# Performance work log

Measured on AMD Instinct MI355X. Metric: run time of the kernel, lower is better.

The kernel has to match this reference:

```python
import jax, jax.numpy as jnp
from jax import lax

D_MODEL = 2048
BATCH = 4
SEQ = 2048
DEPTH = 2

CTX_LEN = 256
GRID_W = 64
MLA_HEADS = 6
MLA_Q_RANK = 512
MLA_KV_RANK = 512
MLA_NOPE = 128
MLA_ROPE = 64
MLA_V = 128
MLA_QK = MLA_NOPE + MLA_ROPE
MLA_OUT = MLA_HEADS * MLA_V
CONV_DIM = 512
CONV_WIDTH = 3
NA_HEADS = 6
NA_HEAD_DIM = 128
NA_DIM = NA_HEADS * NA_HEAD_DIM
NA_WIN_R = 8
NA_WIN_C = 16
MIX_DIM = MLA_OUT + CONV_DIM + NA_DIM
OFF_MLA_Q = 0
OFF_MLA_KV = OFF_MLA_Q + MLA_Q_RANK
OFF_CONV_B = OFF_MLA_KV + MLA_KV_RANK + MLA_ROPE
OFF_CONV_C = OFF_CONV_B + CONV_DIM
OFF_CONV_H = OFF_CONV_C + CONV_DIM
OFF_NA_Q = OFF_CONV_H + CONV_DIM
OFF_NA_K = OFF_NA_Q + NA_DIM
OFF_NA_V = OFF_NA_K + NA_DIM
IN_DIM = OFF_NA_V + NA_DIM
D_FF = -(-8 * D_MODEL // (3 * 256)) * 256
ROPE_THETA = 10000.0
LN_EPS = 1e-6
RMS_EPS = 1e-6
Q_BLOCK = 128
ADA_SCALE = 0.5
DEEPNORM_ALPHA = (2 * DEPTH) ** 0.25
DEEPNORM_BETA = (8 * DEPTH) ** -0.25


def layer_norm(x, g, b):
    xf = x.astype(jnp.float32)
    mu = jnp.mean(xf, axis=-1, keepdims=True)
    var = jnp.mean(jnp.square(xf - mu), axis=-1, keepdims=True)
    return ((xf - mu) * lax.rsqrt(var + LN_EPS) * g + b).astype(x.dtype)


def rms_norm(x, g):
    xf = x.astype(jnp.float32)
    return (xf * lax.rsqrt(jnp.mean(xf * xf, axis=-1, keepdims=True) + RMS_EPS) * g).astype(x.dtype)


def modulate(x, shift, scale):
    return x * (1 + scale) + shift


def heads(z, lo, n_heads, d):
    return z[..., lo:lo + n_heads * d].reshape(*z.shape[:-1], n_heads, d)


def axial_rope_tables(n_tokens, dtype):
    t = jnp.arange(n_tokens)
    row = (t // GRID_W).astype(jnp.float32)
    col = (t % GRID_W).astype(jnp.float32)
    n_freq = MLA_ROPE // 4
    inv = ROPE_THETA ** (-jnp.arange(n_freq, dtype=jnp.float32) / n_freq)
    ar = row[:, None] * inv
    ac = col[:, None] * inv
    ang = jnp.concatenate([ar, ar, ac, ac], axis=-1)
    return jnp.cos(ang).astype(dtype), jnp.sin(ang).astype(dtype)


def apply_axial_rope(x, cos, sin):
    a1, a2, b1, b2 = jnp.split(x, 4, axis=-1)
    rot = jnp.concatenate([-a2, a1, -b2, b1], axis=-1)
    return x * cos + rot * sin


def full_attention(q, k, v):
    scale = q.shape[-1] ** -0.5
    s = jnp.einsum('bqhd,bkhd->bhqk', q, k).astype(jnp.float32) * scale
    p = jax.nn.softmax(s, axis=-1).astype(v.dtype)
    return jnp.einsum('bhqk,bkhd->bqhd', p, v)


def blocked_attention(q, k, v):
    B, S, H, d = q.shape
    nb = S // Q_BLOCK
    qb = jnp.moveaxis(q.reshape(B, nb, Q_BLOCK, H, d), 1, 0)
    o = lax.map(lambda qi: full_attention(qi, k, v), qb)
    return jnp.moveaxis(o, 0, 1).reshape(B, S, H, v.shape[-1])


def mla_queries(z, g_q, w_qb):
    cq = rms_norm(z[..., OFF_MLA_Q:OFF_MLA_Q + MLA_Q_RANK], g_q)
    q = (cq @ w_qb).reshape(*z.shape[:-1], MLA_HEADS, MLA_QK)
    return q[..., :MLA_NOPE], q[..., MLA_NOPE:]


def mla_kv(z, g_kv, w_kvb):
    ckv = rms_norm(z[..., OFF_MLA_KV:OFF_MLA_KV + MLA_KV_RANK], g_kv)
    k_rope = z[..., OFF_MLA_KV + MLA_KV_RANK:OFF_CONV_B]
    kv = (ckv @ w_kvb).reshape(*z.shape[:-1], MLA_HEADS, MLA_NOPE + MLA_V)
    return kv[..., :MLA_NOPE], k_rope, kv[..., MLA_NOPE:]


def mla_keys(k_nope, k_rope):
    kr = jnp.broadcast_to(k_rope[..., None, :], k_nope.shape[:-1] + (MLA_ROPE,))
    return jnp.concatenate([k_nope, kr], axis=-1)


def gated_short_conv(z, w):
    gb = z[..., OFF_CONV_B:OFF_CONV_C]
    gc = z[..., OFF_CONV_C:OFF_CONV_H]
    h = z[..., OFF_CONV_H:OFF_NA_Q]
    u = jnp.pad(gc * h, ((0, 0), (1, 1), (0, 0)))
    y = u[:, :-2] * w[0] + u[:, 1:-1] * w[1] + u[:, 2:] * w[2]
    return gb * y


def neighbourhood_attention(q, k, v, k_ctx, v_ctx, rpb):
    B, S, H, d = q.shape
    rows = S // GRID_W
    kr = min(NA_WIN_R, rows)
    scale = d ** -0.5
    qg = q.reshape(B, rows, GRID_W, H, d)
    kg = k.reshape(B, rows, GRID_W, H, d)
    vg = v.reshape(B, rows, GRID_W, H, d)
    r = jnp.arange(rows)
    r0 = jnp.clip(r - kr // 2, 0, rows - kr)
    row_idx = r0[:, None] + jnp.arange(kr)[None, :]
    k_band = kg[:, row_idx]
    v_band = vg[:, row_idx]
    col = jnp.arange(GRID_W)
    c0 = jnp.clip(col - NA_WIN_C // 2, 0, GRID_W - NA_WIN_C)
    in_win = (col[None, :] >= c0[:, None]) & (col[None, :] < c0[:, None] + NA_WIN_C)
    dr = row_idx - r[:, None] + NA_WIN_R - 1
    dc = jnp.clip(col[None, :] - col[:, None], 1 - NA_WIN_C, NA_WIN_C - 1) + NA_WIN_C - 1
    bias = rpb[:, dr[:, None, :, None], dc[None, :, None, :]]
    s_loc = jnp.einsum('brqhd,brikhd->bhrqik', qg, k_band).astype(jnp.float32) * scale + bias.astype(jnp.float32)
    s_loc = jnp.where(in_win[:, None, :], s_loc, -jnp.inf)
    s_ctx = jnp.einsum('brqhd,bmhd->bhrqm', qg, k_ctx).astype(jnp.float32) * scale
    s = jnp.concatenate([s_loc.reshape(B, H, rows, GRID_W, kr * GRID_W), s_ctx], axis=-1)
    p = jax.nn.softmax(s, axis=-1).astype(v.dtype)
    p_loc = p[..., :kr * GRID_W].reshape(B, H, rows, GRID_W, kr, GRID_W)
    p_ctx = p[..., kr * GRID_W:]
    o = (jnp.einsum('bhrqik,brikhd->brqhd', p_loc, v_band)
         + jnp.einsum('bhrqm,bmhd->brqhd', p_ctx, v_ctx))
    return o.reshape(B, S, H, d)


def swiglu(x, w_gate, w_up, w_down):
    return (jax.nn.silu(x @ w_gate) * (x @ w_up)) @ w_down


def setup_inputs(seed: int = 0) -> dict:
    key = jax.random.key(seed)
    ks = jax.random.split(key, 24)
    L = DEPTH

    def nrm(k, shape, s):
        return jax.random.normal(k, shape, jnp.float32) * s

    return {
        'x': nrm(ks[0], (BATCH, SEQ, D_MODEL), 1.0),
        'c': nrm(ks[1], (BATCH, D_MODEL), 1.0),
        'ctx': nrm(ks[2], (BATCH, CTX_LEN, D_MODEL), 1.0),
        'c_ctx': nrm(ks[3], (D_MODEL,), 1.0),
        'ada_w': nrm(ks[4], (L, D_MODEL, 6 * D_MODEL), ADA_SCALE * D_MODEL ** -0.5),
        'ada_b': nrm(ks[5], (L, 6 * D_MODEL), 0.02),
        'w_in': nrm(ks[6], (L, D_MODEL, IN_DIM), D_MODEL ** -0.5),
        'mla_q_norm': 1.0 + nrm(ks[7], (L, MLA_Q_RANK), 0.02),
        'mla_wq_b': nrm(ks[8], (L, MLA_Q_RANK, MLA_HEADS * MLA_QK), MLA_Q_RANK ** -0.5),
        'mla_kv_norm': 1.0 + nrm(ks[9], (L, MLA_KV_RANK), 0.02),
        'mla_wkv_b': nrm(ks[10], (L, MLA_KV_RANK, MLA_HEADS * (MLA_NOPE + MLA_V)), MLA_KV_RANK ** -0.5),
        'conv_w': nrm(ks[11], (L, CONV_WIDTH, CONV_DIM), CONV_WIDTH ** -0.5),
        'na_rpb': nrm(ks[12], (L, NA_HEADS, 2 * NA_WIN_R - 1, 2 * NA_WIN_C - 1), 0.1),
        'w_out': nrm(ks[13], (L, MIX_DIM, D_MODEL), DEEPNORM_BETA * MIX_DIM ** -0.5),
        'ln1_g': 1.0 + nrm(ks[14], (L, D_MODEL), 0.02),
        'ln1_b': nrm(ks[15], (L, D_MODEL), 0.02),
        'ffn_w_gate': nrm(ks[16], (L, D_MODEL, D_FF), D_MODEL ** -0.5),
        'ffn_w_up': nrm(ks[17], (L, D_MODEL, D_FF), D_MODEL ** -0.5),
        'ffn_w_down': nrm(ks[18], (L, D_FF, D_MODEL), DEEPNORM_BETA * D_FF ** -0.5),
        'ln2_g': 1.0 + nrm(ks[19], (L, D_MODEL), 0.02),
        'ln2_b': nrm(ks[20], (L, D_MODEL), 0.02),
    }


def reference(x, c, ctx, c_ctx, ada_w, ada_b, w_in, mla_q_norm, mla_wq_b, mla_kv_norm, mla_wkv_b,
              conv_w, na_rpb, w_out, ln1_g, ln1_b, ffn_w_gate, ffn_w_up, ffn_w_down, ln2_g, ln2_b):
    B, S, _ = x.shape
    cos, sin = axial_rope_tables(S, x.dtype)
    h_ctx = ctx
    for l in range(DEPTH):
        last = l == DEPTH - 1
        sh1, sc1, g1, sh2, sc2, g2 = jnp.split(jax.nn.silu(c) @ ada_w[l] + ada_b[l], 6, axis=-1)
        csh1, csc1, cg1, csh2, csc2, cg2 = jnp.split(jax.nn.silu(c_ctx) @ ada_w[l] + ada_b[l], 6, axis=-1)

        z_lat = modulate(x, sh1[:, None], sc1[:, None]) @ w_in[l]
        z_ctx = modulate(h_ctx, csh1, csc1) @ w_in[l]

        qn, qr = mla_queries(z_lat, mla_q_norm[l], mla_wq_b[l])
        kn, kr, v = mla_kv(z_lat, mla_kv_norm[l], mla_wkv_b[l])
        q_lat = jnp.concatenate([qn, apply_axial_rope(qr, cos[:, None, :], sin[:, None, :])], axis=-1)
        k_lat = mla_keys(kn, apply_axial_rope(kr, cos, sin))
        ckn, ckr, cv = mla_kv(z_ctx, mla_kv_norm[l], mla_wkv_b[l])
        k_ctx = mla_keys(ckn, ckr)
        a_lat = blocked_attention(q_lat, jnp.concatenate([k_ctx, k_lat], axis=1),
                                  jnp.concatenate([cv, v], axis=1))

        conv_lat = gated_short_conv(z_lat, conv_w[l])

        nq = heads(z_lat, OFF_NA_Q, NA_HEADS, NA_HEAD_DIM)
        nk = heads(z_lat, OFF_NA_K, NA_HEADS, NA_HEAD_DIM)
        nv = heads(z_lat, OFF_NA_V, NA_HEADS, NA_HEAD_DIM)
        cnk = heads(z_ctx, OFF_NA_K, NA_HEADS, NA_HEAD_DIM)
        cnv = heads(z_ctx, OFF_NA_V, NA_HEADS, NA_HEAD_DIM)
        n_lat = neighbourhood_attention(nq, nk, nv, cnk, cnv, na_rpb[l])

        mix = jnp.concatenate([a_lat.reshape(B, S, MLA_OUT), conv_lat, n_lat.reshape(B, S, NA_DIM)], axis=-1)
        x_new = layer_norm(DEEPNORM_ALPHA * x + g1[:, None] * (mix @ w_out[l]), ln1_g[l], ln1_b[l])
        ffn = swiglu(modulate(x_new, sh2[:, None], sc2[:, None]), ffn_w_gate[l], ffn_w_up[l], ffn_w_down[l])
        x_new = layer_norm(DEEPNORM_ALPHA * x_new + g2[:, None] * ffn, ln2_g[l], ln2_b[l])

        if not last:
            cqn, cqr = mla_queries(z_ctx, mla_q_norm[l], mla_wq_b[l])
            a_ctx = full_attention(jnp.concatenate([cqn, cqr], axis=-1), k_ctx, cv)
            conv_ctx = gated_short_conv(z_ctx, conv_w[l])
            cnq = heads(z_ctx, OFF_NA_Q, NA_HEADS, NA_HEAD_DIM)
            n_ctx = full_attention(cnq, cnk, cnv)
            M = h_ctx.shape[1]
            mix_c = jnp.concatenate([a_ctx.reshape(B, M, MLA_OUT), conv_ctx, n_ctx.reshape(B, M, NA_DIM)], axis=-1)
            hc = layer_norm(DEEPNORM_ALPHA * h_ctx + cg1 * (mix_c @ w_out[l]), ln1_g[l], ln1_b[l])
            ffn_c = swiglu(modulate(hc, csh2, csc2), ffn_w_gate[l], ffn_w_up[l], ffn_w_down[l])
            h_ctx = layer_norm(DEEPNORM_ALPHA * hc + cg2 * ffn_c, ln2_g[l], ln2_b[l])
        x = x_new
    return x
```

## Files before the change

### kernel.hip

```cpp
#include <hip/hip_runtime.h>
#include <hip/hip_cooperative_groups.h>
#include <cstdio>
#include <cstdint>
namespace cg = cooperative_groups;

#define LAS __attribute__((address_space(3)))
typedef unsigned short bf16_t;
typedef short bf16x8 __attribute__((ext_vector_type(8)));
typedef short s16x4 __attribute__((ext_vector_type(4)));
typedef float f32x4 __attribute__((ext_vector_type(4)));
typedef float f32x16 __attribute__((ext_vector_type(16)));
typedef unsigned u32x4 __attribute__((ext_vector_type(4)));
typedef unsigned u32x2 __attribute__((ext_vector_type(2)));

constexpr int DM = 2048, NBATCH = 4, SEQ = 2048, CTXL = 256, NLAT = NBATCH * SEQ, NCTX = NBATCH * CTXL, MTOT = NLAT + NCTX;
constexpr int INDIM = 4928, ZLD = 5120, QLD = 3072, FF = 5632, MODLD = 6 * DM;
constexpr int ZC_Q = 0, ZC_KV = 512, ZC_CB = 1024, ZC_CC = 1536, ZC_CH = 2048, ZC_NQ = 2560, ZC_NK = 3328, ZC_NV = 4096, ZC_KR = 4864;
constexpr float LOG2E = 1.4426950408889634f;
constexpr float QS_MLA = 0.07216878364870323f * LOG2E;
constexpr float QS_NA = 0.08838834764831845f * LOG2E;
constexpr float DN_ALPHA = 1.4142135623730951f;
constexpr float LN_EPS = 1e-6f, RMS_EPS = 1e-6f;

constexpr size_t MiB = 1u << 20;
constexpr size_t WS_CTL = 0;
constexpr size_t WS_SSQ = 1 * MiB;
constexpr size_t WS_MOD = 2 * MiB;
constexpr size_t WS_W = 3 * MiB;
constexpr size_t W_IN = 0, W_QKV = 20 * MiB, W_O = 23 * MiB, W_GU = 31 * MiB, W_D = 75 * MiB, W_LAYER = 97 * MiB;
constexpr size_t WS_XM = WS_W + 2 * W_LAYER;
constexpr size_t WS_Z = WS_XM + 36 * MiB;
constexpr size_t WS_QKV = WS_Z + 90 * MiB;
constexpr size_t WS_H = WS_Z;
constexpr size_t WS_MIX = WS_QKV + 54 * MiB;
constexpr size_t WS_Y = WS_MIX + 36 * MiB;
constexpr size_t WS_XMID = WS_Y + 72 * MiB;
constexpr size_t WS_X1 = WS_XMID + 72 * MiB;
constexpr size_t WS_END = WS_X1 + 72 * MiB;
static_assert(WS_END <= 768 * MiB, "d_ws map");

constexpr int LDS_BYTES = 147456;
constexpr int JOB_OFF = 140 * 1024;

__device__ __forceinline__ unsigned cvt_pk_bf16(float lo, float hi) {
    typedef float f32x2_t __attribute__((ext_vector_type(2))); typedef __bf16 bf16x2_t __attribute__((ext_vector_type(2)));
    f32x2_t v = {lo, hi}; bf16x2_t b = __builtin_convertvector(v, bf16x2_t); return __builtin_bit_cast(unsigned, b);
}
__device__ __forceinline__ float bflo(unsigned w) { return __uint_as_float(w << 16); }
__device__ __forceinline__ float bfhi(unsigned w) { return __uint_as_float(w & 0xffff0000u); }
__device__ __forceinline__ u32x4 pack8(const f32x4 a, const f32x4 b) { u32x4 w; w.x = cvt_pk_bf16(a[0], a[1]); w.y = cvt_pk_bf16(a[2], a[3]); w.z = cvt_pk_bf16(b[0], b[1]); w.w = cvt_pk_bf16(b[2], b[3]); return w; }
__device__ __forceinline__ float wave_sum(float v) {
#pragma unroll
    for (int o = 1; o < 64; o <<= 1) v += __shfl_xor(v, o);
    return v;
}
#define LDS_WAIT() asm volatile("s_waitcnt lgkmcnt(0)" ::: "memory")

__device__ __forceinline__ void rope8(f32x4& v0, f32x4& v1, int fq, float pos) {
    const float sgn = (fq < 2) ? -1.f : 1.f;
    const int ib = 8 * (fq & 1);
#pragma unroll
    for (int e = 0; e < 4; ++e) {
        const float p0 = __shfl_xor(v0[e], 32), p1 = __shfl_xor(v1[e], 32);
        const float a0 = pos * __builtin_amdgcn_exp2f(-(float)(ib + e) * 0.8304820237218406f);
        const float a1 = pos * __builtin_amdgcn_exp2f(-(float)(ib + 4 + e) * 0.8304820237218406f);
        const float c0 = __cosf(a0), s0 = __sinf(a0), c1 = __cosf(a1), s1 = __sinf(a1);
        v0[e] = v0[e] * c0 + sgn * p0 * s0; v1[e] = v1[e] * c1 + sgn * p1 * s1;
    }
}

namespace pg8 {
constexpr int BM = 256, BK = 64, HALF = 128, HTB = HALF * BK * 2, STAGE_BYTES = 8 * HTB, NXCD = 8, WGM = 8;
__host__ __device__ __forceinline__ int lds_byte(int r, int c) { const int st = (r >> 4) * 2 + (c >> 5), rr = r & 15, cc = c & 31, ob = rr * 64 + cc * 2; return st * 1024 + (ob ^ (((ob >> 9) & 1) << 5)); }
__host__ __device__ __forceinline__ void stage_rc(int b, int& R, int& C) { const int st = b / 1024, sb = b % 1024, swz = sb ^ (((sb >> 9) & 1) << 5); R = (st >> 1) * 16 + swz / 64; C = (st & 1) * 32 + (swz % 64) / 2; }
__host__ __device__ __forceinline__ int perm32(int rho) { const int n = rho >> 4, i = rho & 15; return 8 * (i >> 2) + 4 * n + (i & 3); }
struct Unit { int pm, pn; };
struct Gemm { const bf16_t* A; const bf16_t* Bt; int lda, ldb, K; int split_pn, split_off; };
struct StaticOrder {
    int nM, nN, nwg, G, c;
    __device__ void init(int nM_, int nN_, int G_, int c_) { nM = nM_; nN = nN_; nwg = nM * nN; G = G_; c = c_; }
    __device__ bool next(int i, Unit& u) const {
        const long L = (long)i * G + c; if (L >= nwg) return false;
        int wgid = (int)L; { const int q = nwg / NXCD, r = nwg % NXCD, xcd = wgid % NXCD, off = wgid / NXCD; wgid = (xcd < r ? xcd * (q + 1) : r * (q + 1) + (xcd - r) * q) + off; }
        const int nig = WGM * nN, gid = wgid / nig, fm = gid * WGM, gsz = (nM - fm) < WGM ? (nM - fm) : WGM;
        u.pm = fm + ((wgid % nig) % gsz); u.pn = (wgid % nig) / gsz; return true;
    }
};
template <class Epi>
__device__ __forceinline__ void gemm_phase(LAS unsigned char* lds, const Gemm g, const StaticOrder& S, const Epi& E, const int tid) {
    const int wid = __builtin_amdgcn_readfirstlane(tid >> 6), lane = tid & 63, wr = wid >> 2, wc = wid & 3, fr = lane & 15, fq = lane >> 4;
    const int nt = g.K / BK;
    unsigned voffA[2], voffB[2];
#pragma unroll
    for (int i = 0; i < 2; ++i) { int R, C; stage_rc(tid * 16 + i * 8192, R, C); const int Rb = (R & ~31) + perm32(R & 31);
        voffA[i] = (unsigned)(R * g.lda + C) * 2u; voffB[i] = (unsigned)(Rb * g.ldb + C) * 2u; }
    const size_t kstep = (size_t)(BK * 2);
    const size_t hstepA = (size_t)HALF * g.lda * 2, hstepB = (size_t)HALF * g.ldb * 2;
    const size_t tstepA = 2 * hstepA, tstepB = 2 * hstepB;
    const unsigned ldsw = (unsigned)wid * 1024u;
    const int aoff = lds_byte(wr * 64 + fr, fq * 8), boff = lds_byte(wc * 32 + fr, fq * 8);
#define PG8_SA(b, h) (((b) * 2 + (h)) * HTB)
#define PG8_SB(b, h) ((4 + (b) * 2 + (h)) * HTB)
#define PG8_STAGE(bufoff, gbase, voff) do { _Pragma("unroll") for (int _i = 0; _i < 2; ++_i) \
        __builtin_amdgcn_global_load_lds((const unsigned*)((const char*)(gbase) + (voff)[_i]), (LAS unsigned*)(lds + (bufoff) + ldsw + _i * 8192), 16, 0, 0); } while (0)
#define PG8_LDA(dst, b, h) do { _Pragma("unroll") for (int m = 0; m < 4; ++m) _Pragma("unroll") for (int k = 0; k < 2; ++k) dst[m][k] = *(const LAS bf16x8*)(lds + PG8_SA(b, h) + aoff + m * 2048 + k * 1024); } while (0)
#define PG8_LDB(dst, b, h) do { _Pragma("unroll") for (int n = 0; n < 2; ++n) _Pragma("unroll") for (int k = 0; k < 2; ++k) dst[n][k] = *(const LAS bf16x8*)(lds + PG8_SB(b, h) + boff + n * 2048 + k * 1024); } while (0)
#define PG8_MMA(ai, bj, At, Bt) do { __builtin_amdgcn_s_setprio(1); _Pragma("unroll") for (int m = 0; m < 4; ++m) _Pragma("unroll") for (int n = 0; n < 2; ++n) _Pragma("unroll") for (int k = 0; k < 2; ++k) \
        acc[ai][bj][m][n] = __builtin_amdgcn_mfma_f32_16x16x32_bf16(Bt[n][k], At[m][k], acc[ai][bj][m][n], 0, 0, 0); __builtin_amdgcn_s_setprio(0); } while (0)
#define PG8_WAIT_V(n) asm volatile("s_waitcnt vmcnt(" #n ")" ::: "memory")
#define PG8_WAIT_L(n) asm volatile("s_waitcnt lgkmcnt(" #n ")" ::: "memory")
#define PG8_BAR __builtin_amdgcn_s_barrier()
#define PG8_SCHED __builtin_amdgcn_sched_barrier(0)
    Unit cur, nxt; int ui = 0;
    if (!S.next(0, cur)) return;
    f32x4 acc[2][2][4][2];
#pragma unroll
    for (int a = 0; a < 2; ++a)
#pragma unroll
        for (int b = 0; b < 2; ++b)
#pragma unroll
            for (int m = 0; m < 4; ++m)
#pragma unroll
                for (int n = 0; n < 2; ++n) acc[a][b][m][n] = (f32x4){0.f, 0.f, 0.f, 0.f};
    bf16x8 At[4][2], B0[2][2], B1[2][2];
    const char* cA = (const char*)g.A + (size_t)cur.pm * tstepA + (cur.pn >= g.split_pn ? g.split_off : 0); const char* cB = (const char*)g.Bt + (size_t)cur.pn * tstepB;
    PG8_STAGE(PG8_SB(0, 0), cB, voffB); PG8_STAGE(PG8_SB(0, 1), cB + hstepB, voffB); PG8_STAGE(PG8_SA(0, 0), cA, voffA); PG8_STAGE(PG8_SA(0, 1), cA + hstepA, voffA);
    if (wr == 1) PG8_BAR;
    PG8_WAIT_V(2); PG8_BAR;
    PG8_STAGE(PG8_SB(1, 0), cB + kstep, voffB); PG8_STAGE(PG8_SA(1, 0), cA + kstep, voffA); PG8_STAGE(PG8_SB(1, 1), cB + hstepB + kstep, voffB);
    PG8_WAIT_V(6); PG8_BAR;
    for (;;) {
        const bool has_next = S.next(ui + 1, nxt);
        const char* nA = has_next ? (const char*)g.A + (size_t)nxt.pm * tstepA + (nxt.pn >= g.split_pn ? g.split_off : 0) : cA; const char* nB = has_next ? (const char*)g.Bt + (size_t)nxt.pn * tstepB : cB;
        for (int t = 0; t < nt; t += 2) {
            const bool last = (t == nt - 2);
            const char* a1 = cA + (size_t)(t + 1) * kstep;
            const char* a2 = last ? nA : cA + (size_t)(t + 2) * kstep; const char* b2 = last ? nB : cB + (size_t)(t + 2) * kstep;
            const char* a3 = a2 + kstep; const char* b3 = b2 + kstep;
            PG8_LDB(B0, 0, 0); PG8_LDB(B1, 0, 1); PG8_SCHED; PG8_LDA(At, 0, 0); PG8_STAGE(PG8_SA(1, 1), a1 + hstepA, voffA);
            PG8_WAIT_V(8); PG8_WAIT_L(0); PG8_BAR; PG8_MMA(0, 0, At, B0); PG8_MMA(0, 1, At, B1); PG8_BAR; PG8_SCHED;
            PG8_LDA(At, 0, 1); PG8_STAGE(PG8_SB(0, 0), b2, voffB); PG8_STAGE(PG8_SB(0, 1), b2 + hstepB, voffB); PG8_STAGE(PG8_SA(0, 0), a2, voffA);
            PG8_WAIT_V(8); PG8_WAIT_L(0); PG8_BAR; PG8_MMA(1, 0, At, B0); PG8_MMA(1, 1, At, B1); PG8_BAR; PG8_SCHED;
            PG8_LDB(B0, 1, 0); PG8_LDB(B1, 1, 1); PG8_SCHED; PG8_LDA(At, 1, 0); PG8_STAGE(PG8_SA(0, 1), a2 + hstepA, voffA);
            PG8_WAIT_V(8); PG8_WAIT_L(0); PG8_BAR; PG8_MMA(0, 0, At, B0); PG8_MMA(0, 1, At, B1); PG8_BAR; PG8_SCHED;
            PG8_LDA(At, 1, 1); PG8_STAGE(PG8_SB(1, 0), b3, voffB); PG8_STAGE(PG8_SB(1, 1), b3 + hstepB, voffB); PG8_STAGE(PG8_SA(1, 0), a3, voffA);
            PG8_WAIT_V(8); PG8_WAIT_L(0); PG8_BAR; PG8_MMA(1, 0, At, B0); PG8_MMA(1, 1, At, B1); PG8_BAR; PG8_SCHED;
        }
        if (wr == 0) PG8_BAR;
        E(acc, cur, wr, wc, fr, fq);
        if (!has_next) break;
#pragma unroll
        for (int a = 0; a < 2; ++a)
#pragma unroll
            for (int b = 0; b < 2; ++b)
#pragma unroll
                for (int m = 0; m < 4; ++m)
// ... 40 lines not shown
            }
    }
};
struct EpiQKV {
    bf16_t* O; const float* ssq;
    __device__ __forceinline__ void operator()(const AccT& acc, const Unit& u, int wr, int wc, int fr, int fq) const {
        const int pn = u.pn, colb = pn * 256 + wc * 32 + 8 * fq; const bool isq = pn < 6;
#pragma unroll
        for (int ai = 0; ai < 2; ++ai)
#pragma unroll
            for (int m = 0; m < 4; ++m) {
                const int row = u.pm * 256 + ai * 128 + wr * 64 + m * 16 + fr;
                float rs = __builtin_amdgcn_rsqf(ssq[(size_t)row * 2 + (isq ? 0 : 1)] * (1.0f / 512.0f) + RMS_EPS); if (isq) rs *= QS_MLA;
                f32x4 a0 = acc[ai][0][m][0] * rs, a1 = acc[ai][0][m][1] * rs, b0 = acc[ai][1][m][0] * rs, b1 = acc[ai][1][m][1] * rs;
                bf16_t* p = O + (size_t)row * QLD + colb;
                *(u32x4*)p = pack8(a0, a1);
                if (isq) {
                    if (wc < 2) { if (u.pm < 32) { const int t = row & (SEQ - 1); rope8(b0, b1, fq, (float)(wc == 0 ? (t >> 6) : (t & 63))); } *(u32x4*)(p + 128) = pack8(b0, b1); }
                } else *(u32x4*)(p + 128) = pack8(b0, b1);
            }
    }
};
struct EpiRes {
    const float* xlat; const float* xctx; const float* gate; float* Yp;
    __device__ __forceinline__ void operator()(const AccT& acc, const Unit& u, int wr, int wc, int fr, int fq) const {
        const int bidx = u.pm < 32 ? (u.pm >> 3) : 4; const float* xr = u.pm < 32 ? xlat : xctx;
        const int colb = u.pn * 256 + wc * 32 + 8 * fq;
        const float* gp = gate + (size_t)bidx * MODLD + colb;
        const f32x4 g00 = *(const f32x4*)gp, g01 = *(const f32x4*)(gp + 4), g10 = *(const f32x4*)(gp + 128), g11 = *(const f32x4*)(gp + 132);
#pragma unroll
        for (int ai = 0; ai < 2; ++ai)
#pragma unroll
            for (int m = 0; m < 4; ++m) {
                const int row = u.pm * 256 + ai * 128 + wr * 64 + m * 16 + fr;
                const float* xp = xr + (size_t)row * DM + colb; float* yp = Yp + (size_t)row * DM + colb;
                const f32x4 x00 = *(const f32x4*)xp, x01 = *(const f32x4*)(xp + 4), x10 = *(const f32x4*)(xp + 128), x11 = *(const f32x4*)(xp + 132);
                *(f32x4*)yp = x00 * DN_ALPHA + g00 * acc[ai][0][m][0]; *(f32x4*)(yp + 4) = x01 * DN_ALPHA + g01 * acc[ai][0][m][1];
                *(f32x4*)(yp + 128) = x10 * DN_ALPHA + g10 * acc[ai][1][m][0]; *(f32x4*)(yp + 132) = x11 * DN_ALPHA + g11 * acc[ai][1][m][1];
            }
    }
};
struct EpiSwiGLU {
    bf16_t* H;
    __device__ __forceinline__ void operator()(const AccT& acc, const Unit& u, int wr, int wc, int fr, int fq) const {
        const int colb = u.pn * 128 + wc * 32 + 8 * fq;
#pragma unroll
        for (int ai = 0; ai < 2; ++ai)
#pragma unroll
            for (int m = 0; m < 4; ++m) {
                const int row = u.pm * 256 + ai * 128 + wr * 64 + m * 16 + fr;
                f32x4 h0, h1;
#pragma unroll
                for (int e = 0; e < 4; ++e) {
                    const float g0 = acc[ai][0][m][0][e], g1 = acc[ai][0][m][1][e];
                    h0[e] = g0 * __builtin_amdgcn_rcpf(1.0f + __builtin_amdgcn_exp2f(-g0 * LOG2E)) * acc[ai][1][m][0][e];
                    h1[e] = g1 * __builtin_amdgcn_rcpf(1.0f + __builtin_amdgcn_exp2f(-g1 * LOG2E)) * acc[ai][1][m][1][e];
                }
                *(u32x4*)(H + (size_t)row * FF + colb) = pack8(h0, h1);
            }
// ... 174 lines not shown

struct Args {
    const float* in[21]; float* out; unsigned char* ws; int ph_lo, ph_hi;
};
constexpr int NPHASE = 18;
#ifndef MK_EN
#define MK_EN 0xFFFF
#endif
#define EN(k) (((MK_EN) >> (k)) & 1)

__device__ __forceinline__ void transpose_item(const float* W, int N, int K, bf16_t* WT, int dst_row0, int k0, int n0, const float* kscale, LAS float* scr, int lane) {
#pragma unroll 8
    for (int i = 0; i < 32; ++i) { const int kk = 2 * i + (lane >> 5); float v = W[(size_t)(k0 + kk) * N + n0 + (lane & 31)]; if (kscale) v *= kscale[k0 + kk]; scr[kk * 33 + (lane & 31)] = v; }
    LDS_WAIT();
    const int c = lane & 7;
#pragma unroll
    for (int j = 0; j < 4; ++j) { const int n = (lane >> 3) + 8 * j; const LAS float* s = scr + (8 * c) * 33 + n;
        u32x4 o; o.x = cvt_pk_bf16(s[0 * 33], s[1 * 33]); o.y = cvt_pk_bf16(s[2 * 33], s[3 * 33]); o.z = cvt_pk_bf16(s[4 * 33], s[5 * 33]); o.w = cvt_pk_bf16(s[6 * 33], s[7 * 33]);
        *(u32x4*)(WT + (size_t)(dst_row0 + n) * K + k0 + 8 * c) = o; }
    LDS_WAIT();
}

template <bool DO_LN>
__device__ __forceinline__ void row_pass(const float* yrow, const float* lg, const float* lb, float* xout, bf16_t* xm, const float* sh, const float* sc, int lane) {
    f32x4 v[8];
#pragma unroll
    for (int j = 0; j < 8; ++j) v[j] = *(const f32x4*)(yrow + 4 * lane + 256 * j);
    if (DO_LN) {
        float s = 0.f;
#pragma unroll
        for (int j = 0; j < 8; ++j) s += (v[j][0] + v[j][1]) + (v[j][2] + v[j][3]);
        const float mean = wave_sum(s) * (1.0f / DM); float q = 0.f;
#pragma unroll
        for (int j = 0; j < 8; ++j) { v[j] = v[j] - mean; q += (v[j][0] * v[j][0] + v[j][1] * v[j][1]) + (v[j][2] * v[j][2] + v[j][3] * v[j][3]); }
        const float rstd = 1.0f / sqrtf(wave_sum(q) * (1.0f / DM) + LN_EPS);
#pragma unroll
        for (int j = 0; j < 8; ++j) { const f32x4 g = *(const f32x4*)(lg + 4 * lane + 256 * j), b = *(const f32x4*)(lb + 4 * lane + 256 * j); v[j] = v[j] * rstd * g + b; }
        if (xout) {
#pragma unroll
            for (int j = 0; j < 8; ++j) *(f32x4*)(xout + 4 * lane + 256 * j) = v[j];
        }
    }
    if (xm) {
#pragma unroll
        for (int j = 0; j < 8; ++j) { const f32x4 a = *(const f32x4*)(sc + 4 * lane + 256 * j), b = *(const f32x4*)(sh + 4 * lane + 256 * j); const f32x4 o = v[j] * (a + 1.0f) + b;
            u32x2 w; w.x = cvt_pk_bf16(o[0], o[1]); w.y = cvt_pk_bf16(o[2], o[3]); *(u32x2*)(xm + 4 * lane + 256 * j) = w; }
    }
}

typedef const __attribute__((address_space(4))) Args* KArgP;
// ... 14 lines not shown
#define kv_norm (ap->in[9])
#define wkv_b (ap->in[10])
#define conv_w (ap->in[11])
#define na_rpb (ap->in[12])
#define w_out (ap->in[13])
#define ln1_g (ap->in[14])
#define ln1_b (ap->in[15])
#define w_gate (ap->in[16])
#define w_up (ap->in[17])
#define w_down (ap->in[18])
#define ln2_g (ap->in[19])
#define ln2_b (ap->in[20])
#define ctl ((unsigned*)(ws + WS_CTL))
#define SSQ ((float*)(ws + WS_SSQ))
#define MOD ((float*)(ws + WS_MOD))
#define XM ((bf16_t*)(ws + WS_XM))
#define Z ((bf16_t*)(ws + WS_Z))
#define QKV ((bf16_t*)(ws + WS_QKV))
#define HB ((bf16_t*)(ws + WS_H))
#define MIX ((bf16_t*)(ws + WS_MIX))
#define Y ((float*)(ws + WS_Y))
#define XMID ((float*)(ws + WS_XMID))
#define X1 ((float*)(ws + WS_X1))
        if (ph == 0) { if (EN(0)) {
            for (int i = bx * 512 + tid; i < 8192; i += G * 512) ctl[i] = 0u;
            for (int i = bx * 512 + tid; i < 2 * MTOT * 2; i += G * 512) SSQ[i] = 0.f;
            {
                LAS float* sL = (LAS float*)lds; LAS float* red = (LAS float*)(lds + 40960);
                if (bx < 192) {
                    for (int i = tid; i < 5 * DM; i += 512) { const int b = i >> 11, k = i & (DM - 1); const float v = (b < 4) ? c_in[b * DM + k] : cctx_in[k]; sL[i] = v / (1.0f + __expf(-v)); }
                    __syncthreads();
                    for (int job = bx; job < 192; job += G) {
                        const int l = job / 96, col0 = (job % 96) * 128, c4 = tid & 31, ks = tid >> 5;
                        const float* Wp = ada_w + ((size_t)l * DM + ks * 128) * MODLD + col0 + c4 * 4;
                        f32x4 a0 = {0.f, 0.f, 0.f, 0.f}, a1 = a0, a2 = a0, a3 = a0, a4 = a0;
#pragma unroll 8
                        for (int k = 0; k < 128; ++k) { const f32x4 w = *(const f32x4*)(Wp + (size_t)k * MODLD); const int kk = ks * 128 + k;
                            a0 += w * sL[kk]; a1 += w * sL[DM + kk]; a2 += w * sL[2 * DM + kk]; a3 += w * sL[3 * DM + kk]; a4 += w * sL[4 * DM + kk]; }
                        *(LAS f32x4*)(red + (ks * 5 + 0) * 128 + c4 * 4) = a0; *(LAS f32x4*)(red + (ks * 5 + 1) * 128 + c4 * 4) = a1; *(LAS f32x4*)(red + (ks * 5 + 2) * 128 + c4 * 4) = a2;
                        *(LAS f32x4*)(red + (ks * 5 + 3) * 128 + c4 * 4) = a3; *(LAS f32x4*)(red + (ks * 5 + 4) * 128 + c4 * 4) = a4;
                        __syncthreads();
                        for (int i = tid; i < 640; i += 512) { const int b = i >> 7, cc = i & 127; float s = ada_b[(size_t)l * MODLD + col0 + cc];
#pragma unroll
                            for (int k2 = 0; k2 < 16; ++k2) s += red[(k2 * 5 + b) * 128 + cc];
                            MOD[((size_t)l * 5 + b) * MODLD + col0 + cc] = s; }
                        __syncthreads();
// ... 23 lines not shown
                    { const int kb = r / 64, n0 = (r % 64) * 32;
                        transpose_item(w_down + (size_t)l * FF * DM, DM, FF, (bf16_t*)(wl + W_D), n0, kb * 64, n0, nullptr, scr, lane); }
                }
                const u32x4 z4 = {0u, 0u, 0u, 0u};
                for (int i = bx * 512 + tid; i < 2 * (192 * 256 + 384 * 64); i += G * 512) {
                    const int l = i / (192 * 256 + 384 * 64); int r = i % (192 * 256 + 384 * 64); unsigned char* wl = ws + WS_W + (size_t)l * W_LAYER;
                    if (r < 192 * 256) { *(u32x4*)((bf16_t*)(wl + W_IN) + (size_t)(4928 + r / 256) * DM + (r % 256) * 8) = z4; }
                    else { r -= 192 * 256; const int rr = r / 64, h = rr / 64, j = rr % 64; *(u32x4*)((bf16_t*)(wl + W_QKV) + (size_t)(h * 256 + 192 + j) * 512 + (r % 64) * 8) = z4; }
                }
            }
        } } else if (ph == 1) { if (EN(1))
            for (int row = bx * 8 + wave; row < MTOT; row += G * 8) {
                const int bidx = row < NLAT ? (row >> 11) : 4; const float* src = row < NLAT ? x_in + (size_t)row * DM : ctx_in + (size_t)(row - NLAT) * DM;
                const float* mod = MOD + (size_t)bidx * MODLD;
                row_pass<false>(src, nullptr, nullptr, nullptr, XM + (size_t)row * DM, mod, mod + DM, lane);
            }
        } else {
            const int l = (ph - 2) >> 3, sub = (ph - 2) & 7; const bool last = (l == 1);
            unsigned char* wl = ws + WS_W + (size_t)l * W_LAYER;
            float* ssq = SSQ + (size_t)l * MTOT * 2;
            const float* modl = MOD + (size_t)l * 5 * MODLD;
            const int nMpost = last ? 32 : 36;
            if (sub == 0) { if (EN(2)) {
                pg8::Gemm g{XM, (const bf16_t*)(wl + W_IN), DM, DM, DM, 1 << 30, 0}; pg8::StaticOrder S; S.init(36, 20, G, bx);
                EpiZ E{Z, ssq}; pg8::gemm_phase(lds, g, S, E, tid);
            } } else if (sub == 1) { if (EN(3)) {
                pg8::Gemm g{Z + ZC_Q, (const bf16_t*)(wl + W_QKV), ZLD, 512, 512, 6, 512 * 2}; pg8::StaticOrder S; S.init(36, 12, G, bx);
                EpiQKV E{QKV, ssq}; pg8::gemm_phase(lds, g, S, E, tid);
            } } else if (sub == 2) { if (EN(4)) {
                unsigned* ctr = ctl + 64 * (1 + l);
                const int nctxq = last ? 0 : 24, nconv = last ? 128 : 144;
                const int J_NA = 192, J_MC = 384, J_NC = J_MC + nctxq, J_CV = J_NC + nctxq, J_END = J_CV + nconv;
                LAS int* jobslot = (LAS int*)(lds + JOB_OFF);
                for (;;) {
                    __syncthreads();
                    if (tid == 0) *jobslot = (int)atomicAdd(ctr, 1u);
                    __syncthreads();
                    const int job = __builtin_amdgcn_readfirstlane(*jobslot);
                    if (job >= J_END) break;
                    int tj = tid; asm volatile("" : "+v"(tj));
                    AttnJob J; J.R0 = 0; J.krow_lo = 0; J.rpb = nullptr; J.ldo = DM;
                    if (job < J_NA) {
                        const int b = job / 48, h = (job / 8) % 6, qb = job % 8;
                        J.Q = QKV + h * 256; J.ldq = QLD; J.Kn = QKV + 1536 + h * 256; J.ldk = QLD; J.Kr = Z + ZC_KR; J.ldkr = ZLD; J.V = QKV + 1536 + h * 256 + 128; J.ldv = QLD;
                        J.O = MIX + h * 128; J.q0 = b * SEQ + qb * 256; J.ctx_base = NLAT + b * CTXL; J.nctx_tiles = 4; J.lat_base = b * SEQ; J.nlat_tiles = 32;
                        if (EN(10)) attn_unit<192, false>(lds, J, tj);
                    } else if (job < J_MC) {
                        const int j = job - J_NA, b = j / 48, h = (j / 8) % 6, rb = j % 8, R0 = 4 * rb;
                        const int klo = min(max(R0 - 4, 0), 24), khi = min(max(R0 - 1, 0), 24) + 7;
                        J.Q = Z + ZC_NQ + h * 128; J.ldq = ZLD; J.Kn = Z + ZC_NK + h * 128; J.ldk = ZLD; J.Kr = nullptr; J.ldkr = 0; J.V = Z + ZC_NV + h * 128; J.ldv = ZLD;
// ... 18 lines not shown
                            const bf16_t* zr = Z + (size_t)row * ZLD;
                            const u32x4 zz = {0u, 0u, 0u, 0u};
                            const u32x4 gb = *(const u32x4*)(zr + ZC_CB + ch);
                            const u32x4 c1 = *(const u32x4*)(zr + ZC_CC + ch), h1 = *(const u32x4*)(zr + ZC_CH + ch);
                            const u32x4 c0v = pos > 0 ? *(const u32x4*)(zr - ZLD + ZC_CC + ch) : zz, h0v = pos > 0 ? *(const u32x4*)(zr - ZLD + ZC_CH + ch) : zz;
                            const u32x4 c2 = pos < len - 1 ? *(const u32x4*)(zr + ZLD + ZC_CC + ch) : zz, h2 = pos < len - 1 ? *(const u32x4*)(zr + ZLD + ZC_CH + ch) : zz;
                            const f32x4 w0a = *(const f32x4*)(cw + ch), w0b = *(const f32x4*)(cw + ch + 4), w1a = *(const f32x4*)(cw + 512 + ch), w1b = *(const f32x4*)(cw + 512 + ch + 4);
                            const f32x4 w2a = *(const f32x4*)(cw + 1024 + ch), w2b = *(const f32x4*)(cw + 1024 + ch + 4);
                            u32x4 o;
#pragma unroll
                            for (int e = 0; e < 4; ++e) {
                                const float wl0 = e < 2 ? w0a[2 * e] : w0b[2 * e - 4], wh0 = e < 2 ? w0a[2 * e + 1] : w0b[2 * e - 3];
                                const float wl1 = e < 2 ? w1a[2 * e] : w1b[2 * e - 4], wh1 = e < 2 ? w1a[2 * e + 1] : w1b[2 * e - 3];
                                const float wl2 = e < 2 ? w2a[2 * e] : w2b[2 * e - 4], wh2 = e < 2 ? w2a[2 * e + 1] : w2b[2 * e - 3];
                                const float ylo = bflo(c0v[e]) * bflo(h0v[e]) * wl0 + bflo(c1[e]) * bflo(h1[e]) * wl1 + bflo(c2[e]) * bflo(h2[e]) * wl2;
                                const float yhi = bfhi(c0v[e]) * bfhi(h0v[e]) * wh0 + bfhi(c1[e]) * bfhi(h1[e]) * wh1 + bfhi(c2[e]) * bfhi(h2[e]) * wh2;
                                o[e] = cvt_pk_bf16(bflo(gb[e]) * ylo, bfhi(gb[e]) * yhi);
                            }
                            *(u32x4*)(MIX + (size_t)row * DM + 768 + ch) = o;
                        }
                    }
                }
            } } else if (sub == 3) { if (EN(5)) {
                pg8::Gemm g{MIX, (const bf16_t*)(wl + W_O), DM, DM, DM, 1 << 30, 0}; pg8::StaticOrder S; S.init(nMpost, 8, G, bx);
                EpiRes E{l == 0 ? x_in : X1, l == 0 ? ctx_in - (size_t)NLAT * DM : X1, modl + 2 * DM, Y}; pg8::gemm_phase(lds, g, S, E, tid);
            } } else if (sub == 4) { if (EN(6)) {
                for (int row = bx * 8 + wave; row < nMpost * 256; row += G * 8) {
                    const int bidx = row < NLAT ? (row >> 11) : 4; const float* mod = modl + (size_t)bidx * MODLD;
                    row_pass<true>(Y + (size_t)row * DM, ln1_g + l * DM, ln1_b + l * DM, XMID + (size_t)row * DM, XM + (size_t)row * DM, mod + 3 * DM, mod + 4 * DM, lane);
                }
            } } else if (sub == 5) { if (EN(7)) {
                pg8::Gemm g{XM, (const bf16_t*)(wl + W_GU), DM, DM, DM, 1 << 30, 0}; pg8::StaticOrder S; S.init(nMpost, 44, G, bx);
                EpiSwiGLU E{HB}; pg8::gemm_phase(lds, g, S, E, tid);
            } } else if (sub == 6) { if (EN(8)) {
                pg8::Gemm g{HB, (const bf16_t*)(wl + W_D), FF, FF, FF, 1 << 30, 0}; pg8::StaticOrder S; S.init(nMpost, 8, G, bx);
                EpiRes E{XMID, XMID, modl + 5 * DM, Y}; pg8::gemm_phase(lds, g, S, E, tid);
            } } else { if (EN(9)) {
                for (int row = bx * 8 + wave; row < nMpost * 256; row += G * 8) {
                    const int bidx = row < NLAT ? (row >> 11) : 4;
                    if (!last) { const float* mod = MOD + (size_t)(5 + bidx) * MODLD;
                        row_pass<true>(Y + (size_t)row * DM, ln2_g + l * DM, ln2_b + l * DM, X1 + (size_t)row * DM, XM + (size_t)row * DM, mod, mod + DM, lane); }
                    else row_pass<true>(Y + (size_t)row * DM, ln2_g + l * DM, ln2_b + l * DM, ap->out + (size_t)row * DM, nullptr, nullptr, nullptr, lane);
                }
            } }
        }
}
__global__ void __launch_bounds__(512, 2) mega_fwd(Args args) {
    extern __shared__ __attribute__((aligned(16))) unsigned char lds_raw[];
    LAS unsigned char* lds = (LAS unsigned char*)lds_raw;
    cg::grid_group grid = cg::this_grid();
    const int G = gridDim.x, bx = blockIdx.x;
    const KArgP ap0 = (KArgP)__builtin_amdgcn_kernarg_segment_ptr();
    const int lo = ap0->ph_lo, hi_ph = ap0->ph_hi;
    volatile LAS unsigned* bst = (volatile LAS unsigned*)(lds + JOB_OFF + 64);
    if (threadIdx.x == 0) { bst[0] = 0u; bst[1] = 0u; }
    __syncthreads();
    XcdBarrier xb; xb.bar = (unsigned*)(ap0->ws + WS_CTL) + 4096; xb.x = 0; xb.st = bst;
#define RUN(k) if (lo <= (k) && (k) < hi_ph) { run_phase((k), lds, ap0, G, bx); if ((k) + 1 < hi_ph) { if ((k) == lo) { grid.sync(); xb = xcd_barrier_post(xb.bar, bst); } else xcd_barrier(xb); } }
    RUN(0) RUN(1) RUN(2) RUN(3) RUN(4) RUN(5) RUN(6) RUN(7) RUN(8) RUN(9) RUN(10) RUN(11) RUN(12) RUN(13) RUN(14) RUN(15) RUN(16) RUN(17)
#undef RUN
}

#ifndef MK_PER_PHASE
#define MK_PER_PHASE 0
// ... 28 lines not shown
```

Before: 2.362 ms.

## Split-K the context-row tiles of the output and FFN-down GEMMs in layer 0

In the non-last layer, the output-projection and FFN-down GEMMs now split the 4 context M-tiles into 8 K-slabs each. Each slab writes a partial result into a new fp32 workspace region, and only the first slab adds the DeepNorm residual. The following LayerNorm row pass sums the 8 slabs for context rows. The intent is to balance work so the 32 extra context tiles do not form a full-K tail round after the 256 latent tiles. The cost is extra fp32 slab traffic and reads in the row pass.

```diff
diff --git a/kernel.hip b/kernel.hip
--- a/kernel.hip
+++ b/kernel.hip
@@ -36,7 +36,8 @@
 constexpr size_t WS_Y = WS_MIX + 36 * MiB;
 constexpr size_t WS_XMID = WS_Y + 72 * MiB;
 constexpr size_t WS_X1 = WS_XMID + 72 * MiB;
-constexpr size_t WS_END = WS_X1 + 72 * MiB;
+constexpr size_t WS_YS = WS_X1 + 72 * MiB;
+constexpr size_t WS_END = WS_YS + 64 * MiB;
 static_assert(WS_END <= 768 * MiB, "d_ws map");
 
 constexpr int LDS_BYTES = 147456;
@@ -74,22 +75,35 @@
 __host__ __device__ __forceinline__ int lds_byte(int r, int c) { const int st = (r >> 4) * 2 + (c >> 5), rr = r & 15, cc = c & 31, ob = rr * 64 + cc * 2; return st * 1024 + (ob ^ (((ob >> 9) & 1) << 5)); }
 __host__ __device__ __forceinline__ void stage_rc(int b, int& R, int& C) { const int st = b / 1024, sb = b % 1024, swz = sb ^ (((sb >> 9) & 1) << 5); R = (st >> 1) * 16 + swz / 64; C = (st & 1) * 32 + (swz % 64) / 2; }
 __host__ __device__ __forceinline__ int perm32(int rho) { const int n = rho >> 4, i = rho & 15; return 8 * (i >> 2) + 4 * n + (i & 3); }
-struct Unit { int pm, pn; };
+struct Unit { int pm, pn, kt0, nkt, ks; };
 struct Gemm { const bf16_t* A; const bf16_t* Bt; int lda, ldb, K; int split_pn, split_off; };
 struct StaticOrder {
-    int nM, nN, nwg, G, c;
-    __device__ void init(int nM_, int nN_, int G_, int c_) { nM = nM_; nN = nN_; nwg = nM * nN; G = G_; c = c_; }
-    __device__ bool next(int i, Unit& u) const {
-        const long L = (long)i * G + c; if (L >= nwg) return false;
+    int nM, nN, nwg, G, c, nkt;
+    __device__ void init(int nM_, int nN_, int G_, int c_, int nkt_) { nM = nM_; nN = nN_; nwg = nM * nN; G = G_; c = c_; nkt = nkt_; }
+    __device__ bool map(long L, Unit& u) const {
+        if (L >= nwg) return false; u.kt0 = 0; u.nkt = nkt; u.ks = 0;
         int wgid = (int)L; { const int q = nwg / NXCD, r = nwg % NXCD, xcd = wgid % NXCD, off = wgid / NXCD; wgid = (xcd < r ? xcd * (q + 1) : r * (q + 1) + (xcd - r) * q) + off; }
         const int nig = WGM * nN, gid = wgid / nig, fm = gid * WGM, gsz = (nM - fm) < WGM ? (nM - fm) : WGM;
         u.pm = fm + ((wgid % nig) % gsz); u.pn = (wgid % nig) / gsz; return true;
     }
+    __device__ bool next(int i, Unit& u) const { return map((long)i * G + c, u); }
 };
-template <class Epi>
-__device__ __forceinline__ void gemm_phase(LAS unsigned char* lds, const Gemm g, const StaticOrder& S, const Epi& E, const int tid) {
+struct SplitOrder {
+    StaticOrder lat; int nN, nk_even, nk_odd;
+    __device__ void init(int nN_, int G_, int c_, int nkt_, int nk_even_, int nk_odd_) { lat.init(32, nN_, G_, c_, nkt_); nN = nN_; nk_even = nk_even_; nk_odd = nk_odd_; }
+    __device__ bool next(int i, Unit& u) const {
+        const long L = (long)i * lat.G + lat.c; const bool isl = L < lat.nwg;
+        Unit a; (void)lat.map(isl ? L : 0, a);
+        const int j = isl ? 0 : (int)(L - lat.nwg);
+        const int sub = j & 7, cu = j >> 3;
+        u.pn = isl ? a.pn : cu % nN; u.pm = isl ? a.pm : 32 + cu / nN; u.ks = isl ? 0 : sub;
+        u.kt0 = isl ? 0 : (sub >> 1) * (nk_even + nk_odd) + (sub & 1) * nk_even; u.nkt = isl ? a.nkt : ((sub & 1) ? nk_odd : nk_even);
+        return isl || j < 4 * nN * 8;
+    }
+};
+template <class Epi, class Sched>
+__device__ __forceinline__ void gemm_phase(LAS unsigned char* lds, const Gemm g, const Sched& S, const Epi& E, const int tid) {
     const int wid = __builtin_amdgcn_readfirstlane(tid >> 6), lane = tid & 63, wr = wid >> 2, wc = wid & 3, fr = lane & 15, fq = lane >> 4;
-    const int nt = g.K / BK;
     unsigned voffA[2], voffB[2];
 #pragma unroll
     for (int i = 0; i < 2; ++i) { int R, C; stage_rc(tid * 16 + i * 8192, R, C); const int Rb = (R & ~31) + perm32(R & 31);
@@ -123,7 +137,7 @@
 #pragma unroll
                 for (int n = 0; n < 2; ++n) acc[a][b][m][n] = (f32x4){0.f, 0.f, 0.f, 0.f};
     bf16x8 At[4][2], B0[2][2], B1[2][2];
-    const char* cA = (const char*)g.A + (size_t)cur.pm * tstepA + (cur.pn >= g.split_pn ? g.split_off : 0); const char* cB = (const char*)g.Bt + (size_t)cur.pn * tstepB;
+    const char* cA = (const char*)g.A + (size_t)cur.pm * tstepA + (cur.pn >= g.split_pn ? g.split_off : 0) + (size_t)cur.kt0 * kstep; const char* cB = (const char*)g.Bt + (size_t)cur.pn * tstepB + (size_t)cur.kt0 * kstep;
     PG8_STAGE(PG8_SB(0, 0), cB, voffB); PG8_STAGE(PG8_SB(0, 1), cB + hstepB, voffB); PG8_STAGE(PG8_SA(0, 0), cA, voffA); PG8_STAGE(PG8_SA(0, 1), cA + hstepA, voffA);
     if (wr == 1) PG8_BAR;
     PG8_WAIT_V(2); PG8_BAR;
@@ -131,7 +145,8 @@
     PG8_WAIT_V(6); PG8_BAR;
     for (;;) {
         const bool has_next = S.next(ui + 1, nxt);
-        const char* nA = has_next ? (const char*)g.A + (size_t)nxt.pm * tstepA + (nxt.pn >= g.split_pn ? g.split_off : 0) : cA; const char* nB = has_next ? (const char*)g.Bt + (size_t)nxt.pn * tstepB : cB;
+        const char* nA = has_next ? (const char*)g.A + (size_t)nxt.pm * tstepA + (nxt.pn >= g.split_pn ? g.split_off : 0) + (size_t)nxt.kt0 * kstep : cA; const char* nB = has_next ? (const char*)g.Bt + (size_t)nxt.pn * tstepB + (size_t)nxt.kt0 * kstep : cB;
+        const int nt = cur.nkt;
         for (int t = 0; t < nt; t += 2) {
             const bool last = (t == nt - 2);
             const char* a1 = cA + (size_t)(t + 1) * kstep;
@@ -218,7 +233,7 @@
     }
 };
 struct EpiRes {
-    const float* xlat; const float* xctx; const float* gate; float* Yp;
+    const float* xlat; const float* xctx; const float* gate; float* Yp; float* YS;
     __device__ __forceinline__ void operator()(const AccT& acc, const Unit& u, int wr, int wc, int fr, int fq) const {
         const int bidx = u.pm < 32 ? (u.pm >> 3) : 4; const float* xr = u.pm < 32 ? xlat : xctx;
         const int colb = u.pn * 256 + wc * 32 + 8 * fq;
@@ -229,8 +244,9 @@
 #pragma unroll
             for (int m = 0; m < 4; ++m) {
                 const int row = u.pm * 256 + ai * 128 + wr * 64 + m * 16 + fr;
-                const float* xp = xr + (size_t)row * DM + colb; float* yp = Yp + (size_t)row * DM + colb;
-                const f32x4 x00 = *(const f32x4*)xp, x01 = *(const f32x4*)(xp + 4), x10 = *(const f32x4*)(xp + 128), x11 = *(const f32x4*)(xp + 132);
+                const float* xp = xr + (size_t)row * DM + colb; float* yp = (u.pm < 32 || YS == nullptr) ? Yp + (size_t)row * DM + colb : YS + ((size_t)u.ks * NCTX + (row - NLAT)) * DM + colb;
+                f32x4 x00 = {0.f, 0.f, 0.f, 0.f}, x01 = x00, x10 = x00, x11 = x00;
+                if (u.kt0 == 0) { x00 = *(const f32x4*)xp; x01 = *(const f32x4*)(xp + 4); x10 = *(const f32x4*)(xp + 128); x11 = *(const f32x4*)(xp + 132); }
                 *(f32x4*)yp = x00 * DN_ALPHA + g00 * acc[ai][0][m][0]; *(f32x4*)(yp + 4) = x01 * DN_ALPHA + g01 * acc[ai][0][m][1];
                 *(f32x4*)(yp + 128) = x10 * DN_ALPHA + g10 * acc[ai][1][m][0]; *(f32x4*)(yp + 132) = x11 * DN_ALPHA + g11 * acc[ai][1][m][1];
             }
@@ -451,10 +467,14 @@
 }
 
 template <bool DO_LN>
-__device__ __forceinline__ void row_pass(const float* yrow, const float* lg, const float* lb, float* xout, bf16_t* xm, const float* sh, const float* sc, int lane) {
+__device__ __forceinline__ void row_pass(const float* yrow, const float* lg, const float* lb, float* xout, bf16_t* xm, const float* sh, const float* sc, int lane, int nslab = 1) {
     f32x4 v[8];
 #pragma unroll
     for (int j = 0; j < 8; ++j) v[j] = *(const f32x4*)(yrow + 4 * lane + 256 * j);
+    for (int sl = 1; sl < nslab; ++sl) {
+#pragma unroll
+        for (int j = 0; j < 8; ++j) v[j] += *(const f32x4*)(yrow + (size_t)sl * NCTX * DM + 4 * lane + 256 * j);
+    }
     if (DO_LN) {
         float s = 0.f;
 #pragma unroll
@@ -515,6 +535,7 @@
 #define Y ((float*)(ws + WS_Y))
 #define XMID ((float*)(ws + WS_XMID))
 #define X1 ((float*)(ws + WS_X1))
+#define YSLAB ((float*)(ws + WS_YS))
         if (ph == 0) { if (EN(0)) {
             for (int i = bx * 512 + tid; i < 8192; i += G * 512) ctl[i] = 0u;
             for (int i = bx * 512 + tid; i < 2 * MTOT * 2; i += G * 512) SSQ[i] = 0.f;
@@ -584,10 +605,10 @@
             const float* modl = MOD + (size_t)l * 5 * MODLD;
             const int nMpost = last ? 32 : 36;
             if (sub == 0) { if (EN(2)) {
-                pg8::Gemm g{XM, (const bf16_t*)(wl + W_IN), DM, DM, DM, 1 << 30, 0}; pg8::StaticOrder S; S.init(36, 20, G, bx);
+                pg8::Gemm g{XM, (const bf16_t*)(wl + W_IN), DM, DM, DM, 1 << 30, 0}; pg8::StaticOrder S; S.init(36, 20, G, bx, DM / 64);
                 EpiZ E{Z, ssq}; pg8::gemm_phase(lds, g, S, E, tid);
             } } else if (sub == 1) { if (EN(3)) {
-                pg8::Gemm g{Z + ZC_Q, (const bf16_t*)(wl + W_QKV), ZLD, 512, 512, 6, 512 * 2}; pg8::StaticOrder S; S.init(36, 12, G, bx);
+                pg8::Gemm g{Z + ZC_Q, (const bf16_t*)(wl + W_QKV), ZLD, 512, 512, 6, 512 * 2}; pg8::StaticOrder S; S.init(36, 12, G, bx, 512 / 64);
                 EpiQKV E{QKV, ssq}; pg8::gemm_phase(lds, g, S, E, tid);
             } } else if (sub == 2) { if (EN(4)) {
                 unsigned* ctr = ctl + 64 * (1 + l);
@@ -652,24 +673,27 @@
                     }
                 }
             } } else if (sub == 3) { if (EN(5)) {
-                pg8::Gemm g{MIX, (const bf16_t*)(wl + W_O), DM, DM, DM, 1 << 30, 0}; pg8::StaticOrder S; S.init(nMpost, 8, G, bx);
-                EpiRes E{l == 0 ? x_in : X1, l == 0 ? ctx_in - (size_t)NLAT * DM : X1, modl + 2 * DM, Y}; pg8::gemm_phase(lds, g, S, E, tid);
+                pg8::Gemm g{MIX, (const bf16_t*)(wl + W_O), DM, DM, DM, 1 << 30, 0};
+                if (!last) { pg8::SplitOrder S; S.init(8, G, bx, DM / 64, 4, 4); EpiRes E{x_in, ctx_in - (size_t)NLAT * DM, modl + 2 * DM, Y, YSLAB}; pg8::gemm_phase(lds, g, S, E, tid); }
+                else { pg8::StaticOrder S; S.init(32, 8, G, bx, DM / 64); EpiRes E{X1, X1, modl + 2 * DM, Y, nullptr}; pg8::gemm_phase(lds, g, S, E, tid); }
             } } else if (sub == 4) { if (EN(6)) {
                 for (int row = bx * 8 + wave; row < nMpost * 256; row += G * 8) {
                     const int bidx = row < NLAT ? (row >> 11) : 4; const float* mod = modl + (size_t)bidx * MODLD;
-                    row_pass<true>(Y + (size_t)row * DM, ln1_g + l * DM, ln1_b + l * DM, XMID + (size_t)row * DM, XM + (size_t)row * DM, mod + 3 * DM, mod + 4 * DM, lane);
+                    const bool slab = row >= NLAT;
+                    row_pass<true>(slab ? YSLAB + (size_t)(row - NLAT) * DM : Y + (size_t)row * DM, ln1_g + l * DM, ln1_b + l * DM, XMID + (size_t)row * DM, XM + (size_t)row * DM, mod + 3 * DM, mod + 4 * DM, lane, slab ? 8 : 1);
                 }
             } } else if (sub == 5) { if (EN(7)) {
-                pg8::Gemm g{XM, (const bf16_t*)(wl + W_GU), DM, DM, DM, 1 << 30, 0}; pg8::StaticOrder S; S.init(nMpost, 44, G, bx);
+                pg8::Gemm g{XM, (const bf16_t*)(wl + W_GU), DM, DM, DM, 1 << 30, 0}; pg8::StaticOrder S; S.init(nMpost, 44, G, bx, DM / 64);
                 EpiSwiGLU E{HB}; pg8::gemm_phase(lds, g, S, E, tid);
             } } else if (sub == 6) { if (EN(8)) {
-                pg8::Gemm g{HB, (const bf16_t*)(wl + W_D), FF, FF, FF, 1 << 30, 0}; pg8::StaticOrder S; S.init(nMpost, 8, G, bx);
-                EpiRes E{XMID, XMID, modl + 5 * DM, Y}; pg8::gemm_phase(lds, g, S, E, tid);
+                pg8::Gemm g{HB, (const bf16_t*)(wl + W_D), FF, FF, FF, 1 << 30, 0}; EpiRes E{XMID, XMID, modl + 5 * DM, Y, last ? nullptr : YSLAB};
+                if (!last) { pg8::SplitOrder S; S.init(8, G, bx, FF / 64, 12, 10); pg8::gemm_phase(lds, g, S, E, tid); }
+                else { pg8::StaticOrder S; S.init(32, 8, G, bx, FF / 64); pg8::gemm_phase(lds, g, S, E, tid); }
             } } else { if (EN(9)) {
                 for (int row = bx * 8 + wave; row < nMpost * 256; row += G * 8) {
                     const int bidx = row < NLAT ? (row >> 11) : 4;
-                    if (!last) { const float* mod = MOD + (size_t)(5 + bidx) * MODLD;
-                        row_pass<true>(Y + (size_t)row * DM, ln2_g + l * DM, ln2_b + l * DM, X1 + (size_t)row * DM, XM + (size_t)row * DM, mod, mod + DM, lane); }
+                    if (!last) { const float* mod = MOD + (size_t)(5 + bidx) * MODLD; const bool slab = row >= NLAT;
+                        row_pass<true>(slab ? YSLAB + (size_t)(row - NLAT) * DM : Y + (size_t)row * DM, ln2_g + l * DM, ln2_b + l * DM, X1 + (size_t)row * DM, XM + (size_t)row * DM, mod, mod + DM, lane, slab ? 8 : 1); }
                     else row_pass<true>(Y + (size_t)row * DM, ln2_g + l * DM, ln2_b + l * DM, ap->out + (size_t)row * DM, nullptr, nullptr, nullptr, lane);
                 }
             } }
```

Measured after the change: 2.300 ms. 2.6% less time.
